# Optimization experiments

Measured on AMD Instinct MI355X. Metric: run time of the kernel, lower is better.

## Reference

```python
import math
import jax, jax.numpy as jnp
from jax import lax

D_MODEL = 1024
BATCH = 1
SEQ = 16384
DEPTH = 1
DEC_BATCH = 8
DEC_SEQ = 32
PAST_LEN = 1024

CHUNK = 64
BAND_PREV = 8
BAND = (BAND_PREV + 1) * CHUNK
REL_CLIP = 128
H_A = 8
HD_A = 64
H_B = 4
HD_B = 64
ROT_DIM = HD_B // 4
ROPE_THETA = 500000.0
N_MEM = 256
H_M = 4
HD_M = D_MODEL // H_M
D_FF = 2816
CONV_W = 3
Q_BLOCK = 128
LN_EPS = 1e-5
DEEPNORM_ALPHA = (2.0 * DEPTH) ** 0.25
DEEPNORM_BETA = (8.0 * DEPTH) ** -0.25
A_WIDTH = H_A * HD_A
B_WIDTH = H_B * 2 * HD_B
MIX_WIDTH = A_WIDTH + B_WIDTH
QKV_DIM = 3 * A_WIDTH + 3 * B_WIDTH


def layer_norm(x, g, b):
    xf = x.astype(jnp.float32)
    mu = jnp.mean(xf, -1, keepdims=True)
    var = jnp.mean(jnp.square(xf - mu), -1, keepdims=True)
    return ((xf - mu) * lax.rsqrt(var + LN_EPS) * g.astype(jnp.float32) + b.astype(jnp.float32)).astype(x.dtype)


def partial_rope(x, pos):
    half = ROT_DIM // 2
    inv = ROPE_THETA ** (-jnp.arange(0, ROT_DIM, 2, dtype=jnp.float32) / ROT_DIM)
    ang = pos.astype(jnp.float32)[:, None] * inv[None, :]
    shp = (1, pos.shape[0]) + (1,) * (x.ndim - 3) + (half,)
    cos, sin = jnp.cos(ang).reshape(shp), jnp.sin(ang).reshape(shp)
    xr = x[..., :ROT_DIM].astype(jnp.float32)
    x1, x2 = xr[..., :half], xr[..., half:]
    rot = jnp.concatenate([x1 * cos - x2 * sin, x2 * cos + x1 * sin], -1)
    return jnp.concatenate([rot.astype(x.dtype), x[..., ROT_DIM:]], -1)


def project_groups(h, w_qkv, pos):
    B, S, _ = h.shape
    z = h @ w_qkv
    qa, ka, va, qb, kb, vb = jnp.split(z, [A_WIDTH, 2 * A_WIDTH, 3 * A_WIDTH, 3 * A_WIDTH + B_WIDTH, 3 * A_WIDTH + 2 * B_WIDTH], axis=-1)
    qa = qa.reshape(B, S, H_A, HD_A)
    ka = ka.reshape(B, S, H_A, HD_A)
    va = va.reshape(B, S, H_A, HD_A)
    qb = partial_rope(qb.reshape(B, S, H_B, 2, HD_B), pos)
    kb = partial_rope(kb.reshape(B, S, H_B, 2, HD_B), pos)
    vb = vb.reshape(B, S, H_B, 2 * HD_B)
    return qa, ka, va, qb, kb, vb


def rel_bias_lookup(rel_bias, rel):
    return rel_bias[:, jnp.clip(rel, -REL_CLIP, REL_CLIP) + REL_CLIP].astype(jnp.float32)


def chunk_band_attn_prompt(q, k, v, rel_bias):
    B, S, H, D = q.shape
    nc = S // CHUNK
    qc = q.reshape(B, nc, CHUNK, H, D)
    pad = ((0, 0), (BAND_PREV * CHUNK, 0), (0, 0), (0, 0))
    kp = jnp.pad(k, pad).reshape(B, nc + BAND_PREV, CHUNK, H, D)
    vp = jnp.pad(v, pad).reshape(B, nc + BAND_PREV, CHUNK, H, D)
    idx = jnp.arange(nc)[:, None] + jnp.arange(BAND_PREV + 1)[None, :]
    kb = kp[:, idx].reshape(B, nc, BAND, H, D)
    vb = vp[:, idx].reshape(B, nc, BAND, H, D)
    s = jnp.einsum('bcqhd,bckhd->bhcqk', qc, kb, preferred_element_type=jnp.float32) * (D ** -0.5)
    koff = jnp.arange(BAND) - BAND_PREV * CHUNK
    rel = jnp.arange(CHUNK)[:, None] - koff[None, :]
    s = s + rel_bias_lookup(rel_bias, rel)[None, :, None]
    valid = (jnp.arange(nc)[:, None] * CHUNK + koff[None, :]) >= 0
    s = jnp.where(valid[None, None, :, None, :], s, -jnp.inf)
    p = jax.nn.softmax(s, axis=-1)
    o = jnp.einsum('bhcqk,bckhd->bcqhd', p, vb.astype(jnp.float32))
    return o.reshape(B, S, H, D).astype(q.dtype)


def chunk_band_attn_sample(q, k_new, v_new, k_past, v_past, rel_bias):
    P, T, D = k_past.shape[1], q.shape[1], q.shape[-1]
    k = jnp.concatenate([k_past, k_new], 1)
    v = jnp.concatenate([v_past, v_new], 1)
    s = jnp.einsum('bqhd,bkhd->bhqk', q, k, preferred_element_type=jnp.float32) * (D ** -0.5)
    koff = jnp.concatenate([jnp.arange(P) - P, jnp.arange(T)])
    rel = jnp.arange(T)[:, None] - koff[None, :]
    s = s + rel_bias_lookup(rel_bias, rel)[None]
    p = jax.nn.softmax(s, axis=-1)
    return jnp.einsum('bhqk,bkhd->bqhd', p, v.astype(jnp.float32)).astype(q.dtype)


def diff_attn_block(q, k, v, q_chunk, k_chunk, lam, lam_init, subln_g):
    s = jnp.einsum('bqhmd,bkhmd->bmhqk', q, k, preferred_element_type=jnp.float32) * (HD_B ** -0.5)
    vis = k_chunk[None, :] <= q_chunk[:, None]
    s = jnp.where(vis, s, -jnp.inf)
    p = jax.nn.softmax(s, axis=-1)
    a = p[:, 0] - lam * p[:, 1]
    o = jnp.einsum('bhqk,bkhe->bqhe', a, v.astype(jnp.float32))
    o = o * lax.rsqrt(jnp.mean(o * o, -1, keepdims=True) + LN_EPS) * subln_g.astype(jnp.float32) * (1.0 - lam_init)
    return o.astype(v.dtype)


def diff_attn_prompt(q, k, v, lam, lam_init, subln_g):
    B, S = q.shape[:2]
    nb = S // Q_BLOCK
    chunk_id = jnp.arange(S) // CHUNK
    qs = jnp.moveaxis(q.reshape(B, nb, Q_BLOCK, H_B, 2, HD_B), 1, 0)
    qc = chunk_id.reshape(nb, Q_BLOCK)
    o = lax.map(lambda a: diff_attn_block(a[0], k, v, a[1], chunk_id, lam, lam_init, subln_g), (qs, qc))
    return jnp.moveaxis(o, 0, 1).reshape(B, S, H_B, 2 * HD_B)


def diff_attn_sample(q, k_new, v_new, k_past, v_past, lam, lam_init, subln_g):
    P, T = k_past.shape[1], q.shape[1]
    k = jnp.concatenate([k_past, k_new], 1)
    v = jnp.concatenate([v_past, v_new], 1)
    k_chunk = jnp.concatenate([jnp.arange(P), P + jnp.arange(T)]) // CHUNK
    q_chunk = (P + jnp.arange(T)) // CHUNK
    return diff_attn_block(q, k, v, q_chunk, k_chunk, lam, lam_init, subln_g)


def merge_groups(oa, ob, w_o):
    B, S = oa.shape[:2]
    return jnp.concatenate([oa.reshape(B, S, A_WIDTH), ob.reshape(B, S, B_WIDTH)], -1) @ w_o


def mem_kv(mem, w_mk, w_mv):
    B = mem.shape[0]
    return (mem @ w_mk).reshape(B, N_MEM, H_M, HD_M), (mem @ w_mv).reshape(B, N_MEM, H_M, HD_M)


def mem_attn(x, mk, mv, w_mq, w_mo):
    B, S, _ = x.shape
    q = (x @ w_mq).reshape(B, S, H_M, HD_M)
    s = jnp.einsum('bqhd,bkhd->bhqk', q, mk, preferred_element_type=jnp.float32) * (HD_M ** -0.5)
    p = jax.nn.softmax(s, axis=-1)
    o = jnp.einsum('bhqk,bkhd->bqhd', p, mv.astype(jnp.float32)).astype(x.dtype)
    return o.reshape(B, S, D_MODEL) @ w_mo


def conv_ffn(x, conv_past, w_up, conv_w, conv_b, w_down):
    S = x.shape[1]
    u = jnp.concatenate([conv_past, x @ w_up], 1)
    c = sum(u[:, j:j + S] * conv_w[j] for j in range(CONV_W)) + conv_b
    gate, val = jnp.split(c, 2, axis=-1)
    return (jax.nn.silu(gate) * val) @ w_down, u[:, -(CONV_W - 1):]


def layer_tail(x, mix, mk, mv, conv_past, ln1_g, ln1_b, w_mq, w_mo, ln2_g, ln2_b, w_up, conv_w, conv_b, w_down, ln3_g, ln3_b):
    x = layer_norm(DEEPNORM_ALPHA * x + mix, ln1_g, ln1_b)
    x = layer_norm(DEEPNORM_ALPHA * x + mem_attn(x, mk, mv, w_mq, w_mo), ln2_g, ln2_b)
    f, conv_new = conv_ffn(x, conv_past, w_up, conv_w, conv_b, w_down)
    x = layer_norm(DEEPNORM_ALPHA * x + f, ln3_g, ln3_b)
    return x, conv_new


def setup_inputs(seed: int = 0) -> dict:
    key = jax.random.key(seed)
    ks = jax.random.split(key, 40)
    a_cache = min(BAND_PREV * CHUNK, PAST_LEN)
    n = lambda i, shape, scale=1.0: jax.random.normal(ks[i], shape, jnp.float32) * scale
    L = DEPTH
    return {
        "x_prompt": n(0, (BATCH, SEQ, D_MODEL)),
        "x_sample": n(1, (DEC_BATCH, DEC_SEQ, D_MODEL)),
        "mem_prompt": n(2, (BATCH, N_MEM, D_MODEL)),
        "cache_a_k": n(3, (L, DEC_BATCH, a_cache, H_A, HD_A)),
        "cache_a_v": n(4, (L, DEC_BATCH, a_cache, H_A, HD_A)),
        "cache_b_k": n(5, (L, DEC_BATCH, PAST_LEN, H_B, 2, HD_B)),
        "cache_b_v": n(6, (L, DEC_BATCH, PAST_LEN, H_B, 2 * HD_B)),
        "cache_mem_k": n(7, (L, DEC_BATCH, N_MEM, H_M, HD_M)),
        "cache_mem_v": n(8, (L, DEC_BATCH, N_MEM, H_M, HD_M)),
        "state_conv": n(9, (L, DEC_BATCH, CONV_W - 1, 2 * D_FF)),
        "w_qkv": n(10, (L, D_MODEL, QKV_DIM), D_MODEL ** -0.5),
        "rel_bias": n(11, (L, H_A, 2 * REL_CLIP + 1), 0.2),
        "lambda_q1": n(12, (L, HD_B), 0.1),
        "lambda_k1": n(13, (L, HD_B), 0.1),
        "lambda_q2": n(14, (L, HD_B), 0.1),
        "lambda_k2": n(15, (L, HD_B), 0.1),
        "subln_g": 1.0 + n(16, (L, 2 * HD_B), 0.02),
        "w_o": n(17, (L, MIX_WIDTH, D_MODEL), MIX_WIDTH ** -0.5 * DEEPNORM_BETA),
        "ln1_g": 1.0 + n(18, (L, D_MODEL), 0.02),
        "ln1_b": n(19, (L, D_MODEL), 0.02),
        "w_mq": n(20, (L, D_MODEL, D_MODEL), D_MODEL ** -0.5),
        "w_mk": n(21, (L, D_MODEL, D_MODEL), D_MODEL ** -0.5),
        "w_mv": n(22, (L, D_MODEL, D_MODEL), D_MODEL ** -0.5),
        "w_mo": n(23, (L, D_MODEL, D_MODEL), D_MODEL ** -0.5 * DEEPNORM_BETA),
        "ln2_g": 1.0 + n(24, (L, D_MODEL), 0.02),
        "ln2_b": n(25, (L, D_MODEL), 0.02),
        "w_up": n(26, (L, D_MODEL, 2 * D_FF), D_MODEL ** -0.5),
        "conv_w": n(27, (L, CONV_W, 2 * D_FF), CONV_W ** -0.5),
        "conv_b": n(28, (L, 2 * D_FF), 0.02),
        "w_down": n(29, (L, D_FF, D_MODEL), D_FF ** -0.5 * DEEPNORM_BETA),
        "ln3_g": 1.0 + n(30, (L, D_MODEL), 0.02),
        "ln3_b": n(31, (L, D_MODEL), 0.02),
    }


def reference(x_prompt, x_sample, mem_prompt, cache_a_k, cache_a_v, cache_b_k, cache_b_v, cache_mem_k, cache_mem_v, state_conv,
              w_qkv, rel_bias, lambda_q1, lambda_k1, lambda_q2, lambda_k2, subln_g, w_o, ln1_g, ln1_b,
              w_mq, w_mk, w_mv, w_mo, ln2_g, ln2_b, w_up, conv_w, conv_b, w_down, ln3_g, ln3_b):
    xp, xs = x_prompt, x_sample
    B, S = xp.shape[:2]
    Bd, T = xs.shape[:2]
    P = cache_b_k.shape[2]
    pos_p = jnp.arange(S)
    pos_s = P + jnp.arange(T)
    keep = min(BAND_PREV * CHUNK, S)
    akp, avp, bkp, bvp, mkp, mvp, cvp = [], [], [], [], [], [], []
    aks, avs, bks, bvs, cvs = [], [], [], [], []
    for l in range(DEPTH):
        lam_init = 0.8 - 0.6 * math.exp(-0.3 * l)
        lam = (jnp.exp(jnp.sum(lambda_q1[l].astype(jnp.float32) * lambda_k1[l].astype(jnp.float32)))
               - jnp.exp(jnp.sum(lambda_q2[l].astype(jnp.float32) * lambda_k2[l].astype(jnp.float32))) + lam_init)
        tail = (ln1_g[l], ln1_b[l], w_mq[l], w_mo[l], ln2_g[l], ln2_b[l], w_up[l], conv_w[l], conv_b[l], w_down[l], ln3_g[l], ln3_b[l])
        qa, ka, va, qb, kb, vb = project_groups(xp, w_qkv[l], pos_p)
        oa = chunk_band_attn_prompt(qa, ka, va, rel_bias[l])
        ob = diff_attn_prompt(qb, kb, vb, lam, lam_init, subln_g[l])
# ... rest of the reference not shown
```

## Files before the change

### kernel.hip

```cpp
#include <hip/hip_runtime.h>
#include <cstdio>
#include <cstdint>

#define LAS __attribute__((address_space(3)))
#define GAS __attribute__((address_space(1)))
typedef unsigned short bf16_t;
typedef short bf16x8 __attribute__((ext_vector_type(8)));
typedef short s16x4 __attribute__((ext_vector_type(4)));
typedef float f32x2 __attribute__((ext_vector_type(2)));
typedef float f32x4 __attribute__((ext_vector_type(4)));
typedef float f32x16 __attribute__((ext_vector_type(16)));
typedef unsigned u32x2 __attribute__((ext_vector_type(2)));
typedef unsigned u32x4 __attribute__((ext_vector_type(4)));
typedef __bf16 bf16x2_t __attribute__((ext_vector_type(2)));

constexpr int DM = 1024, SEQ = 16384, NSAMP = 256, MROWS = SEQ + NSAMP;
constexpr int NQKV = 3072, DFF = 2816, DFF2 = 5632;
constexpr float LN_EPS = 1e-5f;
constexpr float ALPHA = 1.189207115002721f;
constexpr float LOG2E = 1.4426950408889634f;
constexpr float C2 = 0.125f * LOG2E;
constexpr float C2M = 0.0625f * LOG2E;
constexpr size_t OFF_Y = 0, OFF_AKP = 17039360, OFF_AVP = 17301504, OFF_BKP = 17563648, OFF_BVP = 25952256, OFF_MKP = 34340864, OFF_MVP = 34603008,
                 OFF_CVP = 34865152, OFF_AKS = 34876416, OFF_AVS = 35007488, OFF_BKS = 35138560, OFF_BVS = 35269632, OFF_CVS = 35400704;
constexpr size_t MiB = 1u << 20;
constexpr size_t WS_CTL = 0, CTL_ZERO_BYTES = 1 * MiB;
constexpr size_t WS_ROPE = 1 * MiB, WS_BT = 2 * MiB, WS_LAM = 2 * MiB + 32768;
constexpr size_t WS_WQKV = 3 * MiB, WS_WO = 9 * MiB, WS_WMQ = 11 * MiB, WS_WMKV = 13 * MiB, WS_WMO = 17 * MiB, WS_WUP = 19 * MiB, WS_WDN = 30 * MiB;
constexpr size_t WS_MEMB = 36 * MiB, WS_MKB = 36 * MiB + 512 * 1024, WS_MVB = 37 * MiB;
constexpr size_t WS_KAS = 38 * MiB, WS_VAS = 42 * MiB + 512 * 1024, WS_KBS = 47 * MiB, WS_VBS = 55 * MiB + 512 * 1024, WS_MKS = 64 * MiB, WS_MVS = 68 * MiB;
constexpr size_t WS_QKVB = 72 * MiB, WS_XB = 170 * MiB, WS_OD = 170 * MiB, WS_MIXA = 203 * MiB, WS_X1B = 203 * MiB, WS_X2B = 203 * MiB + 4096;
constexpr size_t WS_QM = 72 * MiB, WS_OM = 105 * MiB, WS_H = 72 * MiB;

__device__ __forceinline__ unsigned cvtpk(float lo, float hi) { f32x2 v = {lo, hi}; bf16x2_t b = __builtin_convertvector(v, bf16x2_t); return __builtin_bit_cast(unsigned, b); }
__device__ __forceinline__ bf16_t f2bf(float f) { return (bf16_t)(cvtpk(f, 0.f) & 0xffffu); }

namespace pg8 {
constexpr int BM = 256, BK = 64, HALF = 128, HTB = HALF * BK * 2, STAGE_BYTES = 8 * HTB, NXCD = 8, WGM = 8;
__host__ __device__ __forceinline__ int lds_byte(int r, int c) { const int st = (r >> 4) * 2 + (c >> 5), rr = r & 15, cc = c & 31, ob = rr * 64 + cc * 2; return st * 1024 + (ob ^ (((ob >> 9) & 1) << 5)); }
__host__ __device__ __forceinline__ void stage_rc(int b, int& R, int& C) { const int st = b / 1024, sb = b % 1024, swz = sb ^ (((sb >> 9) & 1) << 5); R = (st >> 1) * 16 + swz / 64; C = (st & 1) * 32 + (swz % 64) / 2; }
__host__ __device__ __forceinline__ int perm32(int rho) { const int n = rho >> 4, i = rho & 15; return 8 * (i >> 2) + 4 * n + (i & 3); }
struct Unit { int pm, pn; };
struct Gemm { const bf16_t* A; const bf16_t* Bt; int lda, ldb, K; };
struct StaticOrder {
    int nM, nN, nwg, G, c;
    __host__ __device__ void init(int nM_, int nN_, int G_, int c_) { nM = nM_; nN = nN_; nwg = nM * nN; G = G_; c = c_; }
    __host__ __device__ bool next(int i, Unit& u) const {
        const long L = (long)i * G + c; if (L >= nwg) return false;
        int wgid = (int)L; { const int q = nwg / NXCD, r = nwg % NXCD, xcd = wgid % NXCD, off = wgid / NXCD; wgid = (xcd < r ? xcd * (q + 1) : r * (q + 1) + (xcd - r) * q) + off; }
        const int nig = WGM * nN, gid = wgid / nig, fm = gid * WGM, gsz = (nM - fm) < WGM ? (nM - fm) : WGM;
        u.pm = fm + ((wgid % nig) % gsz); u.pn = (wgid % nig) / gsz; return true;
    }
};
template <class Epi, int AMODE, bool ALIGN_EPI, bool SP2>
__device__ __forceinline__ void gemm_phase(LAS unsigned char* lds, const Gemm g, const StaticOrder& S, const Epi& E) {
    const int tid = threadIdx.x, wid = __builtin_amdgcn_readfirstlane(tid >> 6), lane = tid & 63, wr = wid >> 2, wc = wid & 3, fr = lane & 15, fq = lane >> 4;
    const int K = g.K, nt = K / BK;
    unsigned voffA[2], voffB[2];
#pragma unroll
    for (int i = 0; i < 2; ++i) { int R, C; stage_rc(tid * 16 + i * 8192, R, C); const int Rb = Epi::PERM ? ((R & ~31) + perm32(R & 31)) : R;
        const int Ra = (AMODE == 1) ? (62 * (R >> 6) + (R & 63)) : R;
        voffA[i] = (unsigned)(Ra * g.lda + C) * 2u; voffB[i] = (unsigned)(Rb * g.ldb + C) * 2u; }
    const size_t kstep = (size_t)(BK * 2);
    const size_t hstepA = (size_t)((AMODE == 1) ? 124 : 128) * g.lda * 2, hstepB = (size_t)HALF * g.ldb * 2;
    const unsigned ldsw = (unsigned)wid * 1024u;
    const int aoff = lds_byte(wr * 64 + fr, fq * 8), boff = lds_byte(wc * 32 + fr, fq * 8);
#define PG8_TILEA(pm) ((const char*)g.A + (ptrdiff_t)((AMODE == 1) ? (248 * (pm) - 2) : (256 * (pm))) * g.lda * 2)
#define PG8_TILEB(pn) ((const char*)g.Bt + (size_t)(256 * (pn)) * g.ldb * 2)
#define PG8_SA(b, h) (((b) * 2 + (h)) * HTB)
#define PG8_SB(b, h) ((4 + (b) * 2 + (h)) * HTB)
#define PG8_STAGE(bufoff, gbase, voff) do { _Pragma("unroll") for (int _i = 0; _i < 2; ++_i) \
        __builtin_amdgcn_global_load_lds((const unsigned*)((const char*)(gbase) + (voff)[_i]), (LAS unsigned*)(lds + (bufoff) + ldsw + _i * 8192), 16, 0, 0); } while (0)
#define PG8_LDA(dst, b, h) do { _Pragma("unroll") for (int m = 0; m < 4; ++m) _Pragma("unroll") for (int k = 0; k < 2; ++k) dst[m][k] = *(const LAS bf16x8*)(lds + PG8_SA(b, h) + aoff + m * 2048 + k * 1024); } while (0)
#define PG8_LDB(dst, b, h) do { _Pragma("unroll") for (int n = 0; n < 2; ++n) _Pragma("unroll") for (int k = 0; k < 2; ++k) dst[n][k] = *(const LAS bf16x8*)(lds + PG8_SB(b, h) + boff + n * 2048 + k * 1024); } while (0)
// ... 546 lines not shown
        unsigned nloc = b.st[0], nx = b.st[1];
        if (nloc == 0u) { xcd_barrier_complete(bar, b.x, nloc, nx); b.st[0] = nloc; b.st[1] = nx; }
        const unsigned old = xb_add(&bar[XB_XSUB(b.x)], 1u);
        const unsigned gen = old / nloc;
        if (old + 1u == (gen + 1u) * nloc) {
            __builtin_amdgcn_fence(__ATOMIC_RELEASE, "agent");
            asm volatile("s_waitcnt vmcnt(0)" ::: "memory");
            const unsigned og = xb_add(&bar[XB_TOP], 1u);
            const unsigned tg = og / nx;
            if (og + 1u == (tg + 1u) * nx) xb_add(&bar[XB_TOPGEN], 1u);
            else XB_SPIN(xb_ld(&bar[XB_TOPGEN]) == tg, bar);
            __builtin_amdgcn_fence(__ATOMIC_ACQUIRE, "agent");
            xb_add(&bar[XB_XGEN(b.x)], 1u);
            asm volatile("s_waitcnt vmcnt(0)" ::: "memory");
        } else {
            XB_SPIN(xb_ld(&bar[XB_XGEN(b.x)]) == gen, bar);
            __builtin_amdgcn_fence(__ATOMIC_ACQUIRE, "agent");
            asm volatile("s_waitcnt vmcnt(0)" ::: "memory");
        }
    }
    __syncthreads();
}

constexpr int NWAVES = 8;
constexpr int RING_BYTES = 131072, LDSCTL_OFF = RING_BYTES, MISC_OFF = LDSCTL_OFF + 320, LDS_BYTES = 147456;
constexpr int CW_BAR = 4096;
constexpr int NPHASE = 13;
#ifndef MK_N_LAUNCHES
#define MK_N_LAUNCHES 1
#endif
constexpr int N_LAUNCHES = MK_N_LAUNCHES;

#define LDS_WAIT() asm volatile("s_waitcnt lgkmcnt(0)" ::: "memory")
__device__ __forceinline__ float wave_sum(float v) {
#pragma unroll
    for (int o = 1; o < 64; o <<= 1) v += __shfl_xor(v, o);
    return v;
}
__device__ __forceinline__ void p0_transpose_item(const float* W, int K, int N, bf16_t* WT, int k0, int n0, int orow0, LAS float* scr, int lane) {
#pragma unroll 8
    for (int i = 0; i < 32; ++i) { const int kk = 2 * i + (lane >> 5); scr[kk * 33 + (lane & 31)] = W[(size_t)(k0 + kk) * N + n0 + (lane & 31)]; }
    LDS_WAIT(); asm volatile("" ::: "memory");
    const int c = lane & 7;
#pragma unroll
    for (int j = 0; j < 4; ++j) { const int n = (lane >> 3) + 8 * j; const LAS float* s = scr + (8 * c) * 33 + n;
        u32x4 o; o.x = cvtpk(s[0 * 33], s[1 * 33]); o.y = cvtpk(s[2 * 33], s[3 * 33]); o.z = cvtpk(s[4 * 33], s[5 * 33]); o.w = cvtpk(s[6 * 33], s[7 * 33]);
        *(u32x4*)(WT + (size_t)(orow0 + n) * K + k0 + 8 * c) = o; }
    LDS_WAIT(); asm volatile("" ::: "memory");
}
__device__ __forceinline__ void sincos_d(double a, double& s, double& c) {
    const double k = __builtin_rint(a * 0.63661977236758134308);
    double r = __builtin_fma(-k, 1.57079632679489655800e+00, a); r = __builtin_fma(-k, 6.12323399573676603587e-17, r);
    const double r2 = r * r;
// ... 37 lines not shown
#define MEMB ((bf16_t*)(ws + WS_MEMB))
#define MKB ((bf16_t*)(ws + WS_MKB))
#define MVB ((bf16_t*)(ws + WS_MVB))
#define KAS ((bf16_t*)(ws + WS_KAS))
#define VAS ((bf16_t*)(ws + WS_VAS))
#define KBS ((bf16_t*)(ws + WS_KBS))
#define VBS ((bf16_t*)(ws + WS_VBS))
#define MKS ((bf16_t*)(ws + WS_MKS))
#define MVS ((bf16_t*)(ws + WS_MVS))
#define QKVB ((bf16_t*)(ws + WS_QKVB))
#define XB ((bf16_t*)(ws + WS_XB))
#define OD ((bf16_t*)(ws + WS_OD))
#define MIXA ((bf16_t*)(ws + WS_MIXA))
#define X1B ((bf16_t*)(ws + WS_X1B))
#define X2B ((bf16_t*)(ws + WS_X2B))
#define QM ((bf16_t*)(ws + WS_QM))
#define OM ((bf16_t*)(ws + WS_OM))
#define HB ((bf16_t*)(ws + WS_H))
#define ROPE ((float*)(ws + WS_ROPE))
#define BT ((float*)(ws + WS_BT))
#define LAMP ((float*)(ws + WS_LAM))
    float* R = out + OFF_Y;

    if (IN(0)) {
        LAS float* scr = (LAS float*)(lds + wave * 16384);
        {
            constexpr int I_QKV = 16 * 96, I_SQ = 16 * 32, I_UP = 16 * 176, I_DN = 44 * 32;
            constexpr int NITEMS = I_QKV + 5 * I_SQ + I_UP + I_DN;
            for (int it = gw; it < NITEMS; it += NGW) {
                int r = it;
                if (r < I_QKV) { const int kb = r / 96, nb = r % 96; p0_transpose_item(args.in[10], 1024, 3072, Wqkv_t, kb * 64, nb * 32, nb * 32, scr, lane); continue; } r -= I_QKV;
                if (r < I_SQ) { const int kb = r / 32, nb = r % 32; p0_transpose_item(args.in[17], 1024, 1024, Wo_t, kb * 64, nb * 32, nb * 32, scr, lane); continue; } r -= I_SQ;
                if (r < I_SQ) { const int kb = r / 32, nb = r % 32; p0_transpose_item(args.in[20], 1024, 1024, Wmq_t, kb * 64, nb * 32, nb * 32, scr, lane); continue; } r -= I_SQ;
                if (r < I_SQ) { const int kb = r / 32, nb = r % 32; p0_transpose_item(args.in[21], 1024, 1024, Wmkv_t, kb * 64, nb * 32, nb * 32, scr, lane); continue; } r -= I_SQ;
                if (r < I_SQ) { const int kb = r / 32, nb = r % 32; p0_transpose_item(args.in[22], 1024, 1024, Wmkv_t, kb * 64, nb * 32, 1024 + nb * 32, scr, lane); continue; } r -= I_SQ;
                if (r < I_SQ) { const int kb = r / 32, nb = r % 32; p0_transpose_item(args.in[23], 1024, 1024, Wmo_t, kb * 64, nb * 32, nb * 32, scr, lane); continue; } r -= I_SQ;
                if (r < I_UP) { const int kb = r / 176, nb = r % 176, n0 = nb * 32, bj = n0 / DFF, f = n0 % DFF; p0_transpose_item(args.in[26], 1024, DFF2, Wup_t, kb * 64, n0, 256 * (f / 128) + 128 * bj + (f % 128), scr, lane); continue; } r -= I_UP;
                { const int kb = r / 32, nb = r % 32; p0_transpose_item(args.in[29], DFF, 1024, Wdn_t, kb * 64, nb * 32, nb * 32, scr, lane); }
            }
        }
        for (int m = gw; m < MROWS + 256; m += NGW) {
            const float* src = (m < SEQ) ? x_prompt + (size_t)m * DM : (m < MROWS) ? x_sample + (size_t)(m - SEQ) * DM : mem_prompt + (size_t)(m - MROWS) * DM;
            bf16_t* dst = (m < MROWS) ? XB + (size_t)m * DM : MEMB + (size_t)(m - MROWS) * DM;
#pragma unroll
            for (int j = 0; j < 4; ++j) { const f32x4 v = *((const f32x4*)src + lane + 64 * j); u32x2 w; w.x = cvtpk(v[0], v[1]); w.y = cvtpk(v[2], v[3]); *((u32x2*)dst + lane + 64 * j) = w; }
        }
        {
// ... 1 lines not shown
            for (int i = gt; i < 8 * 512 * 128; i += NT) { const int b = i / (512 * 128), rem = i % (512 * 128);
                const f32x4 a = *((const f32x4*)args.in[3] + i), v = *((const f32x4*)args.in[4] + i); u32x2 w;
                w.x = cvtpk(a[0], a[1]); w.y = cvtpk(a[2], a[3]); *(u32x2*)(KAS + (size_t)b * 544 * 512 + (size_t)rem * 4) = w;
                w.x = cvtpk(v[0], v[1]); w.y = cvtpk(v[2], v[3]); *(u32x2*)(VAS + (size_t)b * 544 * 512 + (size_t)rem * 4) = w; }
            for (int i = gt; i < 8 * 1024 * 128; i += NT) { const int b = i / (1024 * 128), rem = i % (1024 * 128);
                const f32x4 a = *((const f32x4*)args.in[5] + i), v = *((const f32x4*)args.in[6] + i); u32x2 w;
                w.x = cvtpk(a[0], a[1]); w.y = cvtpk(a[2], a[3]); *(u32x2*)(KBS + (size_t)b * 1056 * 512 + (size_t)rem * 4) = w;
                w.x = cvtpk(v[0], v[1]); w.y = cvtpk(v[2], v[3]); *(u32x2*)(VBS + (size_t)b * 1056 * 512 + (size_t)rem * 4) = w; }
            for (int i = gt; i < 8 * 256 * 256; i += NT) {
                const f32x4 a = *((const f32x4*)args.in[7] + i), v = *((const f32x4*)args.in[8] + i); u32x2 w;
                w.x = cvtpk(a[0], a[1]); w.y = cvtpk(a[2], a[3]); *(u32x2*)(MKS + (size_t)i * 4) = w;
                w.x = cvtpk(v[0], v[1]); w.y = cvtpk(v[2], v[3]); *(u32x2*)(MVS + (size_t)i * 4) = w; }
            for (int i = gt; i < SEQ * 8; i += NT) { const int pos = i >> 3, j = i & 7;
                const double inv = (j == 0) ? 1.0 : (j == 1) ? 0.19392274474868576 : (j == 2) ? 0.03760603093086393 : (j == 3) ? 0.007292664737217109 : (j == 4) ? 0.001414213562373095 :
                                   (j == 5) ? 0.0002742481756762073 : (j == 6) ? 5.318295896944988e-05 : 1.031338537721246e-05;
                double s, c; sincos_d((double)pos * inv, s, c); ROPE[(size_t)pos * 16 + j] = (float)c; ROPE[(size_t)pos * 16 + 8 + j] = (float)s; }
            for (int i = gt; i < 8 * 640; i += NT) { const int h = i / 640, rel = (i % 640) - 63; const int cl = rel < -128 ? -128 : (rel > 128 ? 128 : rel);
                BT[i] = args.in[11][h * 257 + cl + 128] * LOG2E; }
            if (gt == 0) { float s1 = 0.f, s2 = 0.f; for (int d = 0; d < 64; ++d) { s1 += args.in[12][d] * args.in[13][d]; s2 += args.in[14][d] * args.in[15][d]; }
                LAMP[0] = expf(s1) - expf(s2) + 0.2f; }
        }
    }
    SEAM(0);
    if (IN(1)) {
        { pg8::Gemm g{XB, Wqkv_t, DM, DM, DM}; pg8::StaticOrder S; S.init(65, 12, G, bx);
          pg8::EpiQKV E{QKVB, out, ROPE, KAS, VAS, KBS, VBS};
          pg8::gemm_phase<pg8::EpiQKV, 0, true, true>(lds, g, S, E); }
        { pg8::Gemm g{MEMB, Wmkv_t, DM, DM, DM}; pg8::StaticOrder S; S.init(1, 8, G, (bx + G - 12) % G);
          pg8::EpiMemKV E{out, MKB, MVB};
          pg8::gemm_phase<pg8::EpiMemKV, 0, true, true>(lds, g, S, E); }
    }
    SEAM(1);
    if (IN(2)) {
        LAS unsigned char* wl = lds + wave * 8192;
        {
            const int vcu = (G % 8 == 0) ? (bx % 8) * (G / 8) + bx / 8 : bx;
            for (int i = 0; i * G < 1024; ++i) {
                int hmv, qb;
                if (G == 256) { const int s = vcu & 15; hmv = vcu >> 4; qb = (i == 0) ? s : (i == 1) ? 31 - s : (i == 2) ? 32 + s : 63 - s; }
                else { const int u = i * G + vcu; if (u >= 1024) break; hmv = u & 15; qb = 63 - (u >> 4); }
                const int hm = hmv >> 1, vh = hmv & 1;
                attn_body::attn_unit<8>(qb, (const bf16_t*)(ws + WS_QKVB) + 1536 + hm * 64, (const bf16_t*)(ws + WS_QKVB) + 2048 + hm * 64, (const bf16_t*)(ws + WS_QKVB) + 2560 + (hm >> 1) * 128 + vh * 64, NQKV,
                                        (bf16_t*)(ws + WS_OD) + hm * 128 + vh * 64, DM, (char*)lds_raw);
            }
            __syncthreads();
        }
        for (int u = gw; u < 4096; u += NGW) {
            const int qblk = u >> 3, h = u & 7, c = qblk >> 1, klo = (64 * c - 512) < 0 ? 0 : (64 * c - 512), nk = 64 * c + 64 - klo;
            gsa_wave<64, true>(QKVB + (size_t)(qblk * 32) * NQKV + h * 64, NQKV, QKVB + (size_t)klo * NQKV + 512 + h * 64, NQKV, QKVB + (size_t)klo * NQKV + 1024 + h * 64, NQKV, nk,
                               BT + h * 640, qblk * 32 - klo + 63, MIXA + (size_t)(qblk * 32) * DM + h * 64, DM, wl, lane);
        }
        for (int u = gw; u < 192; u += NGW) {
            if (u < 64) { const int b = u >> 3, h = u & 7;
                gsa_wave<64, true>(QKVB + (size_t)(SEQ + b * 32) * NQKV + h * 64, NQKV, KAS + (size_t)b * 544 * 512 + h * 64, 512, VAS + (size_t)b * 544 * 512 + h * 64, 512, 544,
                                   BT + h * 640, 512 + 63, MIXA + (size_t)(SEQ + b * 32) * DM + h * 64, DM, wl, lane);
            } else { const int v = u - 64, b = v >> 4, hmv = v & 15, hm = hmv >> 1, vh = hmv & 1;
                gsa_wave<64, false>(QKVB + (size_t)(SEQ + b * 32) * NQKV + 1536 + hm * 64, NQKV, KBS + (size_t)b * 1056 * 512 + hm * 64, 512, VBS + (size_t)b * 1056 * 512 + (hm >> 1) * 128 + vh * 64, 512, 1056,
                                    nullptr, 0, OD + (size_t)(SEQ + b * 32) * DM + hm * 128 + vh * 64, DM, wl, lane);
            }
        }
    }
    SEAM(2);
    if (IN(3)) {
        const float lam = LAMP[0];
        const int h = lane >> 4, d0 = (lane & 15) * 8;
        f32x4 g0 = *(const f32x4*)(args.in[16] + d0), g1 = *(const f32x4*)(args.in[16] + d0 + 4);
        for (int m = gw; m < MROWS; m += NGW) {
            const u32x4 a = *(const u32x4*)(OD + (size_t)m * DM + h * 256 + d0), b = *(const u32x4*)(OD + (size_t)m * DM + h * 256 + 128 + d0);
            float o[8]; float ss = 0.f;
#pragma unroll
            for (int j = 0; j < 4; ++j) { const unsigned ua = a[j], ub = b[j];
                o[2 * j] = __uint_as_float(ua << 16) - lam * __uint_as_float(ub << 16); o[2 * j + 1] = __uint_as_float(ua & 0xffff0000u) - lam * __uint_as_float(ub & 0xffff0000u);
                ss += o[2 * j] * o[2 * j] + o[2 * j + 1] * o[2 * j + 1]; }
            ss += __shfl_xor(ss, 1); ss += __shfl_xor(ss, 2); ss += __shfl_xor(ss, 4); ss += __shfl_xor(ss, 8);
            const float rn = 0.8f / sqrtf(ss * (1.f / 128.f) + LN_EPS);
            u32x4 w; w.x = cvtpk(o[0] * rn * g0[0], o[1] * rn * g0[1]); w.y = cvtpk(o[2] * rn * g0[2], o[3] * rn * g0[3]); w.z = cvtpk(o[4] * rn * g1[0], o[5] * rn * g1[1]); w.w = cvtpk(o[6] * rn * g1[2], o[7] * rn * g1[3]);
            *(u32x4*)(MIXA + (size_t)m * DM + 512 + h * 128 + d0) = w;
        }
    }
    SEAM(3);
    if (IN(4)) {
        pg8::Gemm g{MIXA, Wo_t, DM, DM, DM}; pg8::StaticOrder S; S.init(65, 4, G, bx);
        pg8::EpiResid E{x_prompt, x_sample, R};
        pg8::gemm_phase<pg8::EpiResid, 0, true, true>(lds, g, S, E);
    }
    SEAM(4);
#define LN_PASS(gp, bp, XO) do { \
        for (int m = gw; m < MROWS; m += NGW) { \
            f32x4* xr = (f32x4*)(R + (size_t)m * DM) + lane; f32x4 v[4]; float s = 0.f; \
            _Pragma("unroll") for (int j = 0; j < 4; ++j) { v[j] = xr[64 * j]; s += (v[j][0] + v[j][1]) + (v[j][2] + v[j][3]); } \
            const float mean = wave_sum(s) * (1.f / DM); float s2 = 0.f; \
            _Pragma("unroll") for (int j = 0; j < 4; ++j) { v[j] = v[j] - mean; s2 += (v[j][0] * v[j][0] + v[j][1] * v[j][1]) + (v[j][2] * v[j][2] + v[j][3] * v[j][3]); } \
            const float rstd = 1.f / sqrtf(wave_sum(s2) * (1.f / DM) + LN_EPS); \
            _Pragma("unroll") for (int j = 0; j < 4; ++j) { const f32x4 gg = *((const f32x4*)(gp) + lane + 64 * j), bb = *((const f32x4*)(bp) + lane + 64 * j); \
                const f32x4 y = v[j] * rstd * gg + bb; xr[64 * j] = y; \
                if (XO) { u32x2 w; w.x = cvtpk(y[0], y[1]); w.y = cvtpk(y[2], y[3]); *((u32x2*)((bf16_t*)(XO) + (size_t)m * DM) + lane + 64 * j) = w; } } \
        } } while (0)
    if (IN(5)) { LN_PASS(args.in[18], args.in[19], X1B); }
    SEAM(5);
    if (IN(6)) {
        pg8::Gemm g{X1B, Wmq_t, DM, DM, DM}; pg8::StaticOrder S; S.init(65, 4, G, bx);
        pg8::EpiBf16S E{QM, DM, C2M};
        pg8::gemm_phase<pg8::EpiBf16S, 0, true, true>(lds, g, S, E);
    }
    SEAM(6);
    if (IN(7)) {
        LAS unsigned char* wl = lds + wave * 8192;
        for (int u = gw; u < 520 * 16; u += NGW) {
            const int qblk = u >> 4, h = (u >> 2) & 3, vc = u & 3;
            const bf16_t* kk = (qblk < 512) ? MKB : MKS + (size_t)(qblk - 512) * 256 * 1024; const bf16_t* vv = (qblk < 512) ? MVB : MVS + (size_t)(qblk - 512) * 256 * 1024;
            gsa_wave<256, false>(QM + (size_t)(qblk * 32) * DM + h * 256, DM, kk + h * 256, DM, vv + h * 256 + vc * 64, DM, 256, nullptr, 0, OM + (size_t)(qblk * 32) * DM + h * 256 + vc * 64, DM, wl, lane);
        }
    }
    SEAM(7);
    if (IN(8)) {
        pg8::Gemm g{OM, Wmo_t, DM, DM, DM}; pg8::StaticOrder S; S.init(65, 4, G, bx);
        pg8::EpiResid E{R, R + (size_t)SEQ * DM, R};
        pg8::gemm_phase<pg8::EpiResid, 0, true, true>(lds, g, S, E);
    }
    SEAM(8);
    if (IN(9)) {
        if (bx == 0) { for (int i = tid; i < 1024; i += NWAVES * 64) ((unsigned*)(ws + WS_X2B - 4096))[i] = 0u; }
        LN_PASS(args.in[24], args.in[25], X2B);
    }
    SEAM(9);
    if (IN(10)) {
        { pg8::Gemm g{X2B, Wup_t, DM, DM, DM}; pg8::StaticOrder S; S.init(67, 22, G, bx);
          pg8::EpiUpConv<false> E{HB, args.in[27], args.in[28], args.in[9], out + OFF_CVP, out + OFF_CVS};
          pg8::gemm_phase<pg8::EpiUpConv<false>, 1, true, true>(lds, g, S, E); }
        { pg8::Gemm g{X2B + (size_t)SEQ * DM, Wup_t, DM, DM, DM}; pg8::StaticOrder S; S.init(1, 22, G, (bx + G - 194) % G);
          pg8::EpiUpConv<true> E{HB, args.in[27], args.in[28], args.in[9], out + OFF_CVP, out + OFF_CVS};
          pg8::gemm_phase<pg8::EpiUpConv<true>, 0, true, true>(lds, g, S, E); }
    }
    SEAM(10);
    if (IN(11)) {
        pg8::Gemm g{HB, Wdn_t, DFF, DFF, DFF}; pg8::StaticOrder S; S.init(65, 4, G, bx);
        pg8::EpiResid E{R, R + (size_t)SEQ * DM, R};
        pg8::gemm_phase<pg8::EpiResid, 0, true, true>(lds, g, S, E);
    }
    SEAM(11);
    if (IN(12)) { LN_PASS(args.in[30], args.in[31], (bf16_t*)nullptr); }
#undef IN
#undef SEAM
}

extern "C" void kernel_launch(void* const* d_in, const int* in_sizes, int n_in, void* d_out, int out_size, void* d_ws, size_t ws_size, hipStream_t stream) {
    static int grid = 0;
    if (grid == 0) {
        int dev = 0, cus = 0;
        if (hipGetDevice(&dev) != hipSuccess || hipDeviceGetAttribute(&cus, hipDeviceAttributeMultiprocessorCount, dev) != hipSuccess) { fprintf(stderr, "kernel_launch: device query failed\n"); grid = -1; return; }
        if (hipFuncSetAttribute((const void*)mk_fwd, hipFuncAttributeMaxDynamicSharedMemorySize, LDS_BYTES) != hipSuccess) { fprintf(stderr, "kernel_launch: hipFuncSetAttribute failed\n"); grid = -1; return; }
        int per_cu = 0;
        if (hipOccupancyMaxActiveBlocksPerMultiprocessor(&per_cu, (const void*)mk_fwd, NWAVES * 64, LDS_BYTES) != hipSuccess || per_cu < 1) fprintf(stderr, "kernel_launch: occupancy query reports %d\n", per_cu);
        (void)hipGetLastError();
        grid = cus;
        fprintf(stderr, "kernel_launch: grid %d, ws %zu, n_in %d, out %d\n", grid, ws_size, n_in, out_size);
    }
    if (grid < 0) return;
    (void)hipMemsetAsync((char*)d_ws + WS_CTL, 0, CTL_ZERO_BYTES, stream);
    Args a{};
    for (int i = 0; i < 32; ++i) a.in[i] = (const float*)d_in[i];
    a.out = (float*)d_out; a.ws = (unsigned char*)d_ws;
    if (N_LAUNCHES == 1) { a.ph_lo = 0; a.ph_hi = NPHASE; a.li = 0; hipLaunchKernelGGL(mk_fwd, dim3(grid), dim3(NWAVES * 64), LDS_BYTES, stream, a); }
    else for (int li = 0; li < NPHASE; ++li) { a.ph_lo = li; a.ph_hi = li + 1; a.li = li; hipLaunchKernelGGL(mk_fwd, dim3(grid), dim3(NWAVES * 64), LDS_BYTES, stream, a); }
// ... 2 lines not shown
```

Measured before the change: 1.791 ms.

## Offload decode-sample stream to a dedicated CU team with local barriers

Splits the decode-sample rows (256 rows) out of every grid-wide GEMM/LN/attention phase. A team of 24 workgroups processes the whole sample path (QKV, attention, combine, out-proj, LNs, memory attention, ConvFFN) from phase 2 onward, synchronised by a lightweight team barrier. Meanwhile the remaining workgroups run prompt-only attention with a restructured, XCD-aligned band-attention schedule. This removes the 65th M-tile and sample tail work from each global phase but shrinks the CU count for prompt attention and adds a fixed-iteration spin barrier. A PROBE_DUP duplication macro is also added, disabled by default.

```diff
diff --git a/kernel.hip b/kernel.hip
--- a/kernel.hip
+++ b/kernel.hip
@@ -31,6 +31,9 @@
 constexpr size_t WS_KAS = 38 * MiB, WS_VAS = 42 * MiB + 512 * 1024, WS_KBS = 47 * MiB, WS_VBS = 55 * MiB + 512 * 1024, WS_MKS = 64 * MiB, WS_MVS = 68 * MiB;
 constexpr size_t WS_QKVB = 72 * MiB, WS_XB = 170 * MiB, WS_OD = 170 * MiB, WS_MIXA = 203 * MiB, WS_X1B = 203 * MiB, WS_X2B = 203 * MiB + 4096;
 constexpr size_t WS_QM = 72 * MiB, WS_OM = 105 * MiB, WS_H = 72 * MiB;
+constexpr size_t WS_SQKV = 236 * MiB, WS_SMIXA = 238 * MiB, WS_SOD = 238 * MiB + 512 * 1024, WS_SX1B = 239 * MiB, WS_SX2B = 239 * MiB + 512 * 1024, WS_SQM = 240 * MiB, WS_SOM = 240 * MiB + 512 * 1024, WS_SH = 241 * MiB;
+constexpr int CW_TEAM = 8192;
+constexpr int TEAM_S = 24, TEAM_J0 = 29;
 
 __device__ __forceinline__ unsigned cvtpk(float lo, float hi) { f32x2 v = {lo, hi}; bf16x2_t b = __builtin_convertvector(v, bf16x2_t); return __builtin_bit_cast(unsigned, b); }
 __device__ __forceinline__ bf16_t f2bf(float f) { return (bf16_t)(cvtpk(f, 0.f) & 0xffffu); }
@@ -43,13 +46,13 @@
 struct Unit { int pm, pn; };
 struct Gemm { const bf16_t* A; const bf16_t* Bt; int lda, ldb, K; };
 struct StaticOrder {
-    int nM, nN, nwg, G, c;
-    __host__ __device__ void init(int nM_, int nN_, int G_, int c_) { nM = nM_; nN = nN_; nwg = nM * nN; G = G_; c = c_; }
+    int nM, nN, nwg, G, c, pm0;
+    __host__ __device__ void init(int nM_, int nN_, int G_, int c_, int pm0_ = 0) { nM = nM_; nN = nN_; nwg = nM * nN; G = G_; c = c_; pm0 = pm0_; }
     __host__ __device__ bool next(int i, Unit& u) const {
         const long L = (long)i * G + c; if (L >= nwg) return false;
         int wgid = (int)L; { const int q = nwg / NXCD, r = nwg % NXCD, xcd = wgid % NXCD, off = wgid / NXCD; wgid = (xcd < r ? xcd * (q + 1) : r * (q + 1) + (xcd - r) * q) + off; }
         const int nig = WGM * nN, gid = wgid / nig, fm = gid * WGM, gsz = (nM - fm) < WGM ? (nM - fm) : WGM;
-        u.pm = fm + ((wgid % nig) % gsz); u.pn = (wgid % nig) / gsz; return true;
+        u.pm = pm0 + fm + ((wgid % nig) % gsz); u.pn = (wgid % nig) / gsz; return true;
     }
 };
 template <class Epi, int AMODE, bool ALIGN_EPI, bool SP2>
@@ -642,6 +645,21 @@
     __syncthreads();
 }
 
+__device__ __forceinline__ void team_barrier(unsigned* cnt, unsigned target) {
+    asm volatile("s_waitcnt vmcnt(0)" ::: "memory");
+    __syncthreads();
+    if (threadIdx.x == 0) {
+        __builtin_amdgcn_fence(__ATOMIC_RELEASE, "agent");
+        asm volatile("s_waitcnt vmcnt(0)" ::: "memory");
+        xb_add(cnt, 1u);
+        unsigned sp = 0;
+        while (xb_ld(cnt) < target) { __builtin_amdgcn_s_sleep(2); if (++sp > (1u << 22)) break; }
+        __builtin_amdgcn_fence(__ATOMIC_ACQUIRE, "agent");
+        asm volatile("s_waitcnt vmcnt(0)" ::: "memory");
+    }
+    __syncthreads();
+}
+
 constexpr int NWAVES = 8;
 constexpr int RING_BYTES = 131072, LDSCTL_OFF = RING_BYTES, MISC_OFF = LDSCTL_OFF + 320, LDS_BYTES = 147456;
 constexpr int CW_BAR = 4096;
@@ -649,6 +667,10 @@
 #ifndef MK_N_LAUNCHES
 #define MK_N_LAUNCHES 1
 #endif
+#ifndef PROBE_DUP
+#define PROBE_DUP -1
+#endif
+#define REP(k) for (int rep_ = 0; rep_ < 1 + (PROBE_DUP == (k) ? 1 : 0); ++rep_)
 constexpr int N_LAUNCHES = MK_N_LAUNCHES;
 
 #define LDS_WAIT() asm volatile("s_waitcnt lgkmcnt(0)" ::: "memory")
@@ -732,7 +754,32 @@
 #define LAMP ((float*)(ws + WS_LAM))
     float* R = out + OFF_Y;
 
-    if (IN(0)) {
+#define LN_PASS(gp, bp, XO, r0, r1, w_, nw_) do { \
+        for (int m = (r0) + (w_); m < (r1); m += (nw_)) { \
+            f32x4* xr = (f32x4*)(R + (size_t)m * DM) + lane; f32x4 v[4]; float s = 0.f; \
+            _Pragma("unroll") for (int j = 0; j < 4; ++j) { v[j] = xr[64 * j]; s += (v[j][0] + v[j][1]) + (v[j][2] + v[j][3]); } \
+            const float mean = wave_sum(s) * (1.f / DM); float s2 = 0.f; \
+            _Pragma("unroll") for (int j = 0; j < 4; ++j) { v[j] = v[j] - mean; s2 += (v[j][0] * v[j][0] + v[j][1] * v[j][1]) + (v[j][2] * v[j][2] + v[j][3] * v[j][3]); } \
+            const float rstd = 1.f / sqrtf(wave_sum(s2) * (1.f / DM) + LN_EPS); \
+            _Pragma("unroll") for (int j = 0; j < 4; ++j) { const f32x4 gg = *((const f32x4*)(gp) + lane + 64 * j), bb = *((const f32x4*)(bp) + lane + 64 * j); \
+                const f32x4 y = v[j] * rstd * gg + bb; xr[64 * j] = y; \
+                if (XO) { u32x2 w; w.x = cvtpk(y[0], y[1]); w.y = cvtpk(y[2], y[3]); *((u32x2*)((bf16_t*)(XO) + (size_t)m * DM) + lane + 64 * j) = w; } } \
+        } } while (0)
+#define COMBINE_ROWS(ODp, MXp, r0, r1, w_, nw_) do { \
+        const float lam = LAMP[0]; const int h = lane >> 4, d0 = (lane & 15) * 8; \
+        const f32x4 g0 = *(const f32x4*)(args.in[16] + d0), g1 = *(const f32x4*)(args.in[16] + d0 + 4); \
+        for (int m = (r0) + (w_); m < (r1); m += (nw_)) { \
+            const u32x4 a = *(const u32x4*)((ODp) + (size_t)m * DM + h * 256 + d0), b = *(const u32x4*)((ODp) + (size_t)m * DM + h * 256 + 128 + d0); \
+            float o[8]; float ss = 0.f; \
+            _Pragma("unroll") for (int j = 0; j < 4; ++j) { const unsigned ua = a[j], ub = b[j]; \
+                o[2 * j] = __uint_as_float(ua << 16) - lam * __uint_as_float(ub << 16); o[2 * j + 1] = __uint_as_float(ua & 0xffff0000u) - lam * __uint_as_float(ub & 0xffff0000u); \
+                ss += o[2 * j] * o[2 * j] + o[2 * j + 1] * o[2 * j + 1]; } \
+            ss += __shfl_xor(ss, 1); ss += __shfl_xor(ss, 2); ss += __shfl_xor(ss, 4); ss += __shfl_xor(ss, 8); \
+            const float rn = 0.8f / sqrtf(ss * (1.f / 128.f) + LN_EPS); \
+            u32x4 w; w.x = cvtpk(o[0] * rn * g0[0], o[1] * rn * g0[1]); w.y = cvtpk(o[2] * rn * g0[2], o[3] * rn * g0[3]); w.z = cvtpk(o[4] * rn * g1[0], o[5] * rn * g1[1]); w.w = cvtpk(o[6] * rn * g1[2], o[7] * rn * g1[3]); \
+            *(u32x4*)((MXp) + (size_t)m * DM + 512 + h * 128 + d0) = w; \
+        } } while (0)
+    if (IN(0)) REP(0) {
         LAS float* scr = (LAS float*)(lds + wave * 16384);
         {
             constexpr int I_QKV = 16 * 96, I_SQ = 16 * 32, I_UP = 16 * 176, I_DN = 44 * 32;
@@ -780,124 +827,138 @@
         }
     }
     SEAM(0);
-    if (IN(1)) {
-        { pg8::Gemm g{XB, Wqkv_t, DM, DM, DM}; pg8::StaticOrder S; S.init(65, 12, G, bx);
-          pg8::EpiQKV E{QKVB, out, ROPE, KAS, VAS, KBS, VBS};
-          pg8::gemm_phase<pg8::EpiQKV, 0, true, true>(lds, g, S, E); }
-        { pg8::Gemm g{MEMB, Wmkv_t, DM, DM, DM}; pg8::StaticOrder S; S.init(1, 8, G, (bx + G - 12) % G);
-          pg8::EpiMemKV E{out, MKB, MVB};
-          pg8::gemm_phase<pg8::EpiMemKV, 0, true, true>(lds, g, S, E); }
+    if (IN(1)) REP(1) {
+        pg8::Gemm g{XB, Wqkv_t, DM, DM, DM}; pg8::StaticOrder S; S.init(64, 12, G, bx);
+        pg8::EpiQKV E{QKVB, out, ROPE, KAS, VAS, KBS, VBS};
+        pg8::gemm_phase<pg8::EpiQKV, 0, true, true>(lds, g, S, E);
     }
     SEAM(1);
     if (IN(2)) {
+      const int xcd = bx & 7, jx = bx >> 3;
+      if (jx < TEAM_J0) {
         LAS unsigned char* wl = lds + wave * 8192;
-        {
-            const int vcu = (G % 8 == 0) ? (bx % 8) * (G / 8) + bx / 8 : bx;
-            for (int i = 0; i * G < 1024; ++i) {
-                int hmv, qb;
-                if (G == 256) { const int s = vcu & 15; hmv = vcu >> 4; qb = (i == 0) ? s : (i == 1) ? 31 - s : (i == 2) ? 32 + s : 63 - s; }
-                else { const int u = i * G + vcu; if (u >= 1024) break; hmv = u & 15; qb = 63 - (u >> 4); }
-                const int hm = hmv >> 1, vh = hmv & 1;
+        REP(2) {
+            for (int k = 0; k < 5; ++k) {
+                const int i = (k & 1) ? (k + 1) * TEAM_J0 - 1 - jx : k * TEAM_J0 + jx;
+                if (i >= 128) break;
+                const int qb = 63 - (i >> 1), vh = i & 1, hm = xcd;
                 attn_body::attn_unit<8>(qb, (const bf16_t*)(ws + WS_QKVB) + 1536 + hm * 64, (const bf16_t*)(ws + WS_QKVB) + 2048 + hm * 64, (const bf16_t*)(ws + WS_QKVB) + 2560 + (hm >> 1) * 128 + vh * 64, NQKV,
                                         (bf16_t*)(ws + WS_OD) + hm * 128 + vh * 64, DM, (char*)lds_raw);
             }
             __syncthreads();
         }
-        for (int u = gw; u < 4096; u += NGW) {
+        const int agw = (xcd * TEAM_J0 + jx) * NWAVES + wave, ANW = 8 * TEAM_J0 * NWAVES;
+        REP(20) for (int u = agw; u < 4096; u += ANW) {
             const int qblk = u >> 3, h = u & 7, c = qblk >> 1, klo = (64 * c - 512) < 0 ? 0 : (64 * c - 512), nk = 64 * c + 64 - klo;
             gsa_wave<64, true>(QKVB + (size_t)(qblk * 32) * NQKV + h * 64, NQKV, QKVB + (size_t)klo * NQKV + 512 + h * 64, NQKV, QKVB + (size_t)klo * NQKV + 1024 + h * 64, NQKV, nk,
                                BT + h * 640, qblk * 32 - klo + 63, MIXA + (size_t)(qblk * 32) * DM + h * 64, DM, wl, lane);
         }
-        for (int u = gw; u < 192; u += NGW) {
+      } else {
+        const int ts = (jx - TEAM_J0) * 8 + xcd, tgw = ts * NWAVES + wave, TNW = TEAM_S * NWAVES;
+        unsigned tb = 0;
+#define TEAM_BAR() do { ++tb; team_barrier((unsigned*)(ctl + CW_TEAM), (unsigned)TEAM_S * tb); } while (0)
+        LAS unsigned char* wl = lds + wave * 8192;
+        bf16_t* SQKV = (bf16_t*)(ws + WS_SQKV); bf16_t* SMIXA = (bf16_t*)(ws + WS_SMIXA); bf16_t* SOD = (bf16_t*)(ws + WS_SOD);
+        { pg8::Gemm g{XB, Wqkv_t, DM, DM, DM}; pg8::StaticOrder S; S.init(1, 12, TEAM_S, ts, 64);
+          pg8::EpiQKV E{SQKV - (size_t)SEQ * NQKV, out, ROPE, KAS, VAS, KBS, VBS};
+          pg8::gemm_phase<pg8::EpiQKV, 0, true, true>(lds, g, S, E); }
+        { pg8::Gemm g{MEMB, Wmkv_t, DM, DM, DM}; pg8::StaticOrder S; S.init(1, 8, TEAM_S, (ts + TEAM_S - 12) % TEAM_S);
+          pg8::EpiMemKV E{out, MKB, MVB};
+          pg8::gemm_phase<pg8::EpiMemKV, 0, true, true>(lds, g, S, E); }
+        TEAM_BAR();
+        for (int u = tgw; u < 192; u += TNW) {
             if (u < 64) { const int b = u >> 3, h = u & 7;
-                gsa_wave<64, true>(QKVB + (size_t)(SEQ + b * 32) * NQKV + h * 64, NQKV, KAS + (size_t)b * 544 * 512 + h * 64, 512, VAS + (size_t)b * 544 * 512 + h * 64, 512, 544,
-                                   BT + h * 640, 512 + 63, MIXA + (size_t)(SEQ + b * 32) * DM + h * 64, DM, wl, lane);
+                gsa_wave<64, true>(SQKV + (size_t)(b * 32) * NQKV + h * 64, NQKV, KAS + (size_t)b * 544 * 512 + h * 64, 512, VAS + (size_t)b * 544 * 512 + h * 64, 512, 544,
+                                   BT + h * 640, 512 + 63, SMIXA + (size_t)(b * 32) * DM + h * 64, DM, wl, lane);
             } else { const int v = u - 64, b = v >> 4, hmv = v & 15, hm = hmv >> 1, vh = hmv & 1;
-                gsa_wave<64, false>(QKVB + (size_t)(SEQ + b * 32) * NQKV + 1536 + hm * 64, NQKV, KBS + (size_t)b * 1056 * 512 + hm * 64, 512, VBS + (size_t)b * 1056 * 512 + (hm >> 1) * 128 + vh * 64, 512, 1056,
-                                    nullptr, 0, OD + (size_t)(SEQ + b * 32) * DM + hm * 128 + vh * 64, DM, wl, lane);
+                gsa_wave<64, false>(SQKV + (size_t)(b * 32) * NQKV + 1536 + hm * 64, NQKV, KBS + (size_t)b * 1056 * 512 + hm * 64, 512, VBS + (size_t)b * 1056 * 512 + (hm >> 1) * 128 + vh * 64, 512, 1056,
+                                    nullptr, 0, SOD + (size_t)(b * 32) * DM + hm * 128 + vh * 64, DM, wl, lane);
             }
         }
+        TEAM_BAR();
+        COMBINE_ROWS(SOD, SMIXA, 0, NSAMP, tgw, TNW);
+        TEAM_BAR();
+        { pg8::Gemm g{SMIXA - (size_t)SEQ * DM, Wo_t, DM, DM, DM}; pg8::StaticOrder S; S.init(1, 4, TEAM_S, ts, 64);
+          pg8::EpiResid E{x_prompt, x_sample, R};
+          pg8::gemm_phase<pg8::EpiResid, 0, true, true>(lds, g, S, E); }
+        TEAM_BAR();
+        LN_PASS(args.in[18], args.in[19], (bf16_t*)(ws + WS_SX1B) - (size_t)SEQ * DM, SEQ, MROWS, tgw, TNW);
+        TEAM_BAR();
+        { pg8::Gemm g{(bf16_t*)(ws + WS_SX1B) - (size_t)SEQ * DM, Wmq_t, DM, DM, DM}; pg8::StaticOrder S; S.init(1, 4, TEAM_S, ts, 64);
+          pg8::EpiBf16S E{(bf16_t*)(ws + WS_SQM) - (size_t)SEQ * DM, DM, C2M};
+          pg8::gemm_phase<pg8::EpiBf16S, 0, true, true>(lds, g, S, E); }
+        TEAM_BAR();
+        for (int u = tgw; u < 128; u += TNW) { const int b = u >> 4, h = (u >> 2) & 3, vc = u & 3;
+            gsa_wave<256, false>((bf16_t*)(ws + WS_SQM) + (size_t)(b * 32) * DM + h * 256, DM, MKS + (size_t)b * 256 * 1024 + h * 256, DM, MVS + (size_t)b * 256 * 1024 + h * 256 + vc * 64, DM, 256, nullptr, 0,
+                                 (bf16_t*)(ws + WS_SOM) + (size_t)(b * 32) * DM + h * 256 + vc * 64, DM, wl, lane); }
+        TEAM_BAR();
+        { pg8::Gemm g{(bf16_t*)(ws + WS_SOM) - (size_t)SEQ * DM, Wmo_t, DM, DM, DM}; pg8::StaticOrder S; S.init(1, 4, TEAM_S, ts, 64);
+          pg8::EpiResid E{R, R + (size_t)SEQ * DM, R};
+          pg8::gemm_phase<pg8::EpiResid, 0, true, true>(lds, g, S, E); }
+        TEAM_BAR();
+        LN_PASS(args.in[24], args.in[25], (bf16_t*)(ws + WS_SX2B) - (size_t)SEQ * DM, SEQ, MROWS, tgw, TNW);
+        TEAM_BAR();
+        { pg8::Gemm g{(bf16_t*)(ws + WS_SX2B), Wup_t, DM, DM, DM}; pg8::StaticOrder S; S.init(1, 22, TEAM_S, ts);
+          pg8::EpiUpConv<true> E{(bf16_t*)(ws + WS_SH) - (size_t)SEQ * DFF, args.in[27], args.in[28], args.in[9], out + OFF_CVP, out + OFF_CVS};
+          pg8::gemm_phase<pg8::EpiUpConv<true>, 0, true, true>(lds, g, S, E); }
+        TEAM_BAR();
+        { pg8::Gemm g{(bf16_t*)(ws + WS_SH) - (size_t)SEQ * DFF, Wdn_t, DFF, DFF, DFF}; pg8::StaticOrder S; S.init(1, 4, TEAM_S, ts, 64);
+          pg8::EpiResid E{R, R + (size_t)SEQ * DM, R};
+          pg8::gemm_phase<pg8::EpiResid, 0, true, true>(lds, g, S, E); }
+        TEAM_BAR();
+        LN_PASS(args.in[30], args.in[31], (bf16_t*)nullptr, SEQ, MROWS, tgw, TNW);
+#undef TEAM_BAR
+      }
     }
     SEAM(2);
-    if (IN(3)) {
-        const float lam = LAMP[0];
-        const int h = lane >> 4, d0 = (lane & 15) * 8;
-        f32x4 g0 = *(const f32x4*)(args.in[16] + d0), g1 = *(const f32x4*)(args.in[16] + d0 + 4);
-        for (int m = gw; m < MROWS; m += NGW) {
-            const u32x4 a = *(const u32x4*)(OD + (size_t)m * DM + h * 256 + d0), b = *(const u32x4*)(OD + (size_t)m * DM + h * 256 + 128 + d0);
-            float o[8]; float ss = 0.f;
-#pragma unroll
-            for (int j = 0; j < 4; ++j) { const unsigned ua = a[j], ub = b[j];
-                o[2 * j] = __uint_as_float(ua << 16) - lam * __uint_as_float(ub << 16); o[2 * j + 1] = __uint_as_float(ua & 0xffff0000u) - lam * __uint_as_float(ub & 0xffff0000u);
-                ss += o[2 * j] * o[2 * j] + o[2 * j + 1] * o[2 * j + 1]; }
-            ss += __shfl_xor(ss, 1); ss += __shfl_xor(ss, 2); ss += __shfl_xor(ss, 4); ss += __shfl_xor(ss, 8);
-            const float rn = 0.8f / sqrtf(ss * (1.f / 128.f) + LN_EPS);
-            u32x4 w; w.x = cvtpk(o[0] * rn * g0[0], o[1] * rn * g0[1]); w.y = cvtpk(o[2] * rn * g0[2], o[3] * rn * g0[3]); w.z = cvtpk(o[4] * rn * g1[0], o[5] * rn * g1[1]); w.w = cvtpk(o[6] * rn * g1[2], o[7] * rn * g1[3]);
-            *(u32x4*)(MIXA + (size_t)m * DM + 512 + h * 128 + d0) = w;
-        }
-    }
+    if (IN(3)) REP(3) { COMBINE_ROWS(OD, MIXA, 0, SEQ, gw, NGW); }
     SEAM(3);
-    if (IN(4)) {
-        pg8::Gemm g{MIXA, Wo_t, DM, DM, DM}; pg8::StaticOrder S; S.init(65, 4, G, bx);
+    if (IN(4)) REP(4) {
+        pg8::Gemm g{MIXA, Wo_t, DM, DM, DM}; pg8::StaticOrder S; S.init(64, 4, G, bx);
         pg8::EpiResid E{x_prompt, x_sample, R};
         pg8::gemm_phase<pg8::EpiResid, 0, true, true>(lds, g, S, E);
     }
     SEAM(4);
-#define LN_PASS(gp, bp, XO) do { \
-        for (int m = gw; m < MROWS; m += NGW) { \
-            f32x4* xr = (f32x4*)(R + (size_t)m * DM) + lane; f32x4 v[4]; float s = 0.f; \
-            _Pragma("unroll") for (int j = 0; j < 4; ++j) { v[j] = xr[64 * j]; s += (v[j][0] + v[j][1]) + (v[j][2] + v[j][3]); } \
-            const float mean = wave_sum(s) * (1.f / DM); float s2 = 0.f; \
-            _Pragma("unroll") for (int j = 0; j < 4; ++j) { v[j] = v[j] - mean; s2 += (v[j][0] * v[j][0] + v[j][1] * v[j][1]) + (v[j][2] * v[j][2] + v[j][3] * v[j][3]); } \
-            const float rstd = 1.f / sqrtf(wave_sum(s2) * (1.f / DM) + LN_EPS); \
-            _Pragma("unroll") for (int j = 0; j < 4; ++j) { const f32x4 gg = *((const f32x4*)(gp) + lane + 64 * j), bb = *((const f32x4*)(bp) + lane + 64 * j); \
-                const f32x4 y = v[j] * rstd * gg + bb; xr[64 * j] = y; \
-                if (XO) { u32x2 w; w.x = cvtpk(y[0], y[1]); w.y = cvtpk(y[2], y[3]); *((u32x2*)((bf16_t*)(XO) + (size_t)m * DM) + lane + 64 * j) = w; } } \
-        } } while (0)
-    if (IN(5)) { LN_PASS(args.in[18], args.in[19], X1B); }
+    if (IN(5)) { LN_PASS(args.in[18], args.in[19], X1B, 0, SEQ, gw, NGW); }
     SEAM(5);
-    if (IN(6)) {
-        pg8::Gemm g{X1B, Wmq_t, DM, DM, DM}; pg8::StaticOrder S; S.init(65, 4, G, bx);
+    if (IN(6)) REP(6) {
+        pg8::Gemm g{X1B, Wmq_t, DM, DM, DM}; pg8::StaticOrder S; S.init(64, 4, G, bx);
         pg8::EpiBf16S E{QM, DM, C2M};
         pg8::gemm_phase<pg8::EpiBf16S, 0, true, true>(lds, g, S, E);
     }
     SEAM(6);
-    if (IN(7)) {
+    if (IN(7)) REP(7) {
         LAS unsigned char* wl = lds + wave * 8192;
-        for (int u = gw; u < 520 * 16; u += NGW) {
+        for (int u = gw; u < 512 * 16; u += NGW) {
             const int qblk = u >> 4, h = (u >> 2) & 3, vc = u & 3;
-            const bf16_t* kk = (qblk < 512) ? MKB : MKS + (size_t)(qblk - 512) * 256 * 1024; const bf16_t* vv = (qblk < 512) ? MVB : MVS + (size_t)(qblk - 512) * 256 * 1024;
-            gsa_wave<256, false>(QM + (size_t)(qblk * 32) * DM + h * 256, DM, kk + h * 256, DM, vv + h * 256 + vc * 64, DM, 256, nullptr, 0, OM + (size_t)(qblk * 32) * DM + h * 256 + vc * 64, DM, wl, lane);
+            gsa_wave<256, false>(QM + (size_t)(qblk * 32) * DM + h * 256, DM, MKB + h * 256, DM, MVB + h * 256 + vc * 64, DM, 256, nullptr, 0, OM + (size_t)(qblk * 32) * DM + h * 256 + vc * 64, DM, wl, lane);
         }
     }
     SEAM(7);
     if (IN(8)) {
-        pg8::Gemm g{OM, Wmo_t, DM, DM, DM}; pg8::StaticOrder S; S.init(65, 4, G, bx);
+        pg8::Gemm g{OM, Wmo_t, DM, DM, DM}; pg8::StaticOrder S; S.init(64, 4, G, bx);
         pg8::EpiResid E{R, R + (size_t)SEQ * DM, R};
         pg8::gemm_phase<pg8::EpiResid, 0, true, true>(lds, g, S, E);
     }
     SEAM(8);
     if (IN(9)) {
         if (bx == 0) { for (int i = tid; i < 1024; i += NWAVES * 64) ((unsigned*)(ws + WS_X2B - 4096))[i] = 0u; }
-        LN_PASS(args.in[24], args.in[25], X2B);
+        LN_PASS(args.in[24], args.in[25], X2B, 0, SEQ, gw, NGW);
     }
     SEAM(9);
-    if (IN(10)) {
+    if (IN(10)) REP(10) {
         { pg8::Gemm g{X2B, Wup_t, DM, DM, DM}; pg8::StaticOrder S; S.init(67, 22, G, bx);
           pg8::EpiUpConv<false> E{HB, args.in[27], args.in[28], args.in[9], out + OFF_CVP, out + OFF_CVS};
           pg8::gemm_phase<pg8::EpiUpConv<false>, 1, true, true>(lds, g, S, E); }
-        { pg8::Gemm g{X2B + (size_t)SEQ * DM, Wup_t, DM, DM, DM}; pg8::StaticOrder S; S.init(1, 22, G, (bx + G - 194) % G);
-          pg8::EpiUpConv<true> E{HB, args.in[27], args.in[28], args.in[9], out + OFF_CVP, out + OFF_CVS};
-          pg8::gemm_phase<pg8::EpiUpConv<true>, 0, true, true>(lds, g, S, E); }
     }
     SEAM(10);
     if (IN(11)) {
-        pg8::Gemm g{HB, Wdn_t, DFF, DFF, DFF}; pg8::StaticOrder S; S.init(65, 4, G, bx);
+        pg8::Gemm g{HB, Wdn_t, DFF, DFF, DFF}; pg8::StaticOrder S; S.init(64, 4, G, bx);
         pg8::EpiResid E{R, R + (size_t)SEQ * DM, R};
         pg8::gemm_phase<pg8::EpiResid, 0, true, true>(lds, g, S, E);
     }
     SEAM(11);
-    if (IN(12)) { LN_PASS(args.in[30], args.in[31], (bf16_t*)nullptr); }
+    if (IN(12)) { LN_PASS(args.in[30], args.in[31], (bf16_t*)nullptr, 0, SEQ, gw, NGW); }
 #undef IN
 #undef SEAM
 }
```

Result: faster. 1.592 ms (-11.1%).
